# Kernel tuning notes

Measured on AMD Instinct MI355X. Metric: run time of the kernel, lower is better.

Reference implementation:

```python
"""Hybrid autoregressive decoder trunk: DEPTH layers of parallel head groups
(differential attention | short gated convolution | RWKV-7 time mixing) sharing one
RMSNorm, one combined input projection and one output projection, followed by a
squared-ReLU MLP, then a final RMSNorm.

Inputs:  x (BATCH, SEQ, D_MODEL) float32, per-layer parameters stacked on a leading DEPTH axis.
Output:  (BATCH, SEQ, D_MODEL)
"""
import math
import jax, jax.numpy as jnp
from jax import lax
import numpy as np

D_MODEL = 1024
BATCH = 8
SEQ = 4096
DEPTH = 2

HEAD_DIM = 64
ATT_HEADS = 6
CONV_GROUPS = 4
RWKV_HEADS = 6
ATT_W = ATT_HEADS * HEAD_DIM
CONV_W = CONV_GROUPS * HEAD_DIM
RWKV_W = RWKV_HEADS * HEAD_DIM
D_MIX = ATT_W + CONV_W + RWKV_W
DIFF_HALF = HEAD_DIM // 2
CONV_K = 3
DECAY_LORA = 64
ICLR_LORA = 64
GATE_LORA = 128
RWKV_SPLITS = (RWKV_W, RWKV_W, RWKV_W, DECAY_LORA, ICLR_LORA, GATE_LORA)
RWKV_COLS = 3 * RWKV_W + DECAY_LORA + ICLR_LORA + GATE_LORA
N_IN = 3 * ATT_W + 3 * CONV_W + RWKV_COLS
D_FF = 4 * D_MODEL
Q_BLOCK = 128
NORM_EPS = 1e-6
GN_EPS = 64e-5


def _split_points(sizes):
    return [int(s) for s in np.cumsum(sizes)[:-1]]


def rms_norm(x, g):
    xf = x.astype(jnp.float32)
    y = xf * lax.rsqrt(jnp.mean(xf * xf, axis=-1, keepdims=True) + NORM_EPS)
    return (y * g.astype(jnp.float32)).astype(x.dtype)


def diff_attention(q, k, v, lam, subln_g, lambda_init):
    '''Causal NoPE differential attention. q,k,v: (B,S,ATT_W) -> (B,S,ATT_W).'''
    bsz, seq, _ = q.shape
    nb = seq // Q_BLOCK
    q = q.astype(jnp.float32).reshape(bsz, seq, ATT_HEADS, 2, DIFF_HALF).transpose(3, 0, 2, 1, 4)
    k = k.astype(jnp.float32).reshape(bsz, seq, ATT_HEADS, 2, DIFF_HALF).transpose(3, 0, 2, 1, 4)
    v = v.astype(jnp.float32).reshape(bsz, seq, ATT_HEADS, HEAD_DIM).transpose(0, 2, 1, 3)
    q_blocks = q.reshape(2, bsz, ATT_HEADS, nb, Q_BLOCK, DIFF_HALF).transpose(3, 0, 1, 2, 4, 5)
    key_pos = jnp.arange(seq)
    lam = lam.astype(jnp.float32)
    scale = DIFF_HALF ** -0.5

    def one_block(args):
        q_blk, blk = args
        q_pos = blk * Q_BLOCK + jnp.arange(Q_BLOCK)
        causal = key_pos[None, :] <= q_pos[:, None]
        s = jnp.einsum('nbhqd,nbhkd->nbhqk', q_blk, k) * scale
        p = jax.nn.softmax(jnp.where(causal, s, -jnp.inf), axis=-1)
        return jnp.einsum('bhqk,bhkd->bhqd', p[0] - lam * p[1], v)

    o = lax.map(one_block, (q_blocks, jnp.arange(nb)))
    o = o.transpose(1, 0, 3, 2, 4).reshape(bsz, seq, ATT_HEADS, HEAD_DIM)
    o = o * lax.rsqrt(jnp.mean(o * o, axis=-1, keepdims=True) + NORM_EPS)
    o = o * subln_g.astype(jnp.float32) * (1.0 - lambda_init)
    return o.reshape(bsz, seq, ATT_W)


def short_conv(b, c, u, conv_w):
    '''y = B * causal_depthwise_conv3(C * u); conv_w (CONV_K, CONV_W), taps oldest -> current.'''
    seq = u.shape[1]
    z = c * u
    zp = jnp.pad(z, ((0, 0), (CONV_K - 1, 0), (0, 0)))
    y = sum(conv_w[j] * zp[:, j:j + seq] for j in range(CONV_K))
    return b * y


def rwkv7_time_mix(p, shift_mu, w0, w_up, a0, a_up, g_up, k_k, k_a, r_k, lnx_g, lnx_b):
    '''RWKV-7 time mixing on projected columns p: (B,S,RWKV_COLS) -> (B,S,RWKV_W).'''
    f32 = jnp.float32
    bsz, seq, _ = p.shape
    p = p.astype(f32)
    p_prev = jnp.pad(p, ((0, 0), (1, 0), (0, 0)))[:, :seq]
    z = p + shift_mu.astype(f32) * (p_prev - p)
    r, k, v, w_dn, a_dn, g_dn = jnp.split(z, _split_points(RWKV_SPLITS), axis=-1)
    w = w0.astype(f32) + jnp.tanh(w_dn) @ w_up.astype(f32)
    decay = jnp.exp(-jnp.exp(-jax.nn.softplus(-w) - 0.5))
    a = jax.nn.sigmoid(a0.astype(f32) + a_dn @ a_up.astype(f32))
    g = jax.nn.sigmoid(g_dn) @ g_up.astype(f32)
    kk = k * k_k.astype(f32)
    k = k * (1.0 + (a - 1.0) * k_a.astype(f32))
    heads = lambda t: t.reshape(bsz, seq, RWKV_HEADS, HEAD_DIM)
    r, decay, k, v, kk, a = [heads(t) for t in (r, decay, k, v, kk, a)]
    kk = kk / jnp.maximum(jnp.sqrt(jnp.sum(kk * kk, axis=-1, keepdims=True)), 1e-12)

    def step(state, inp):
        r_t, w_t, k_t, v_t, kk_t, a_t = inp
        sa = jnp.einsum('bhvk,bhk->bhv', state, -kk_t)
        state = (state * w_t[:, :, None, :]
                 + sa[..., None] * (kk_t * a_t)[:, :, None, :]
                 + v_t[..., None] * k_t[:, :, None, :])
        y_t = jnp.einsum('bhvk,bhk->bhv', state, r_t)
        return state, y_t

    xs = tuple(t.transpose(1, 0, 2, 3) for t in (r, decay, k, v, kk, a))
    state0 = jnp.zeros((bsz, RWKV_HEADS, HEAD_DIM, HEAD_DIM), f32)
    _, y = lax.scan(step, state0, xs)
    y = y.transpose(1, 0, 2, 3)
    mu = jnp.mean(y, axis=-1, keepdims=True)
    var = jnp.mean(jnp.square(y - mu), axis=-1, keepdims=True)
    yn = (y - mu) * lax.rsqrt(var + GN_EPS)
    yn = yn * lnx_g.astype(f32).reshape(RWKV_HEADS, HEAD_DIM) + lnx_b.astype(f32).reshape(RWKV_HEADS, HEAD_DIM)
    bonus = jnp.sum(r * k * r_k.astype(f32), axis=-1, keepdims=True) * v
    return (yn + bonus).reshape(bsz, seq, RWKV_W) * g


def setup_inputs(seed: int = 0) -> dict:
    key = jax.random.key(seed)
    ks = iter(jax.random.split(key, 32))
    f32 = jnp.float32
    nrm = lambda shape, scale: jax.random.normal(next(ks), shape, f32) * scale
    uni = lambda shape: jax.random.uniform(next(ks), shape, f32)
    L = DEPTH
    return {
        'x': nrm((BATCH, SEQ, D_MODEL), 1.0),
        'norm_mix_g': 1.0 + nrm((L, D_MODEL), 0.02),
        'w_in': nrm((L, D_MODEL, N_IN), D_MODEL ** -0.5),
        'lam_q1': nrm((L, DIFF_HALF), 0.1),
        'lam_k1': nrm((L, DIFF_HALF), 0.1),
        'lam_q2': nrm((L, DIFF_HALF), 0.1),
        'lam_k2': nrm((L, DIFF_HALF), 0.1),
        'subln_g': 1.0 + nrm((L, HEAD_DIM), 0.02),
        'conv_w': nrm((L, CONV_K, CONV_W), CONV_K ** -0.5),
        'shift_mu': uni((L, RWKV_COLS)),
        'rwkv_w0': -6.0 + 5.0 * uni((L, RWKV_W)),
        'rwkv_w_up': nrm((L, DECAY_LORA, RWKV_W), 0.1 * DECAY_LORA ** -0.5),
        'rwkv_a0': nrm((L, RWKV_W), 0.1),
        'rwkv_a_up': nrm((L, ICLR_LORA, RWKV_W), 0.5 * ICLR_LORA ** -0.5),
        'rwkv_g_up': nrm((L, GATE_LORA, RWKV_W), GATE_LORA ** -0.5),
        'rwkv_k_k': 0.85 + nrm((L, RWKV_W), 0.02),
        'rwkv_k_a': 1.0 + nrm((L, RWKV_W), 0.02),
        'rwkv_r_k': nrm((L, RWKV_HEADS, HEAD_DIM), 0.1),
        'lnx_g': 1.0 + nrm((L, RWKV_W), 0.02),
        'lnx_b': nrm((L, RWKV_W), 0.02),
        'w_out': nrm((L, D_MIX, D_MODEL), D_MIX ** -0.5),
        'norm_mlp_g': 1.0 + nrm((L, D_MODEL), 0.02),
        'w_mlp_up': nrm((L, D_MODEL, D_FF), D_MODEL ** -0.5),
        'w_mlp_down': nrm((L, D_FF, D_MODEL), D_FF ** -0.5),
        'final_norm_g': 1.0 + nrm((D_MODEL,), 0.02),
    }


def reference(x, norm_mix_g, w_in, lam_q1, lam_k1, lam_q2, lam_k2, subln_g, conv_w,
              shift_mu, rwkv_w0, rwkv_w_up, rwkv_a0, rwkv_a_up, rwkv_g_up, rwkv_k_k,
              rwkv_k_a, rwkv_r_k, lnx_g, lnx_b, w_out, norm_mlp_g, w_mlp_up, w_mlp_down,
              final_norm_g):
    f32 = jnp.float32
    for l in range(DEPTH):
        h = rms_norm(x, norm_mix_g[l])
        proj = h @ w_in[l]
        p_att, p_conv, p_rwkv = jnp.split(proj, [3 * ATT_W, 3 * ATT_W + 3 * CONV_W], axis=-1)

        q, k, v = jnp.split(p_att, 3, axis=-1)
        lambda_init = 0.8 - 0.6 * math.exp(-0.3 * l)
        lam = (jnp.exp(jnp.sum(lam_q1[l].astype(f32) * lam_k1[l].astype(f32)))
               - jnp.exp(jnp.sum(lam_q2[l].astype(f32) * lam_k2[l].astype(f32)))
               + lambda_init)
        o_att = diff_attention(q, k, v, lam, subln_g[l], lambda_init)

        b_gate, c_gate, u = jnp.split(p_conv, 3, axis=-1)
        o_conv = short_conv(b_gate, c_gate, u, conv_w[l])

        o_rwkv = rwkv7_time_mix(p_rwkv, shift_mu[l], rwkv_w0[l], rwkv_w_up[l], rwkv_a0[l],
                                rwkv_a_up[l], rwkv_g_up[l], rwkv_k_k[l], rwkv_k_a[l],
                                rwkv_r_k[l], lnx_g[l], lnx_b[l])

        mixed = jnp.concatenate([o_att.astype(x.dtype), o_conv.astype(x.dtype),
                                 o_rwkv.astype(x.dtype)], axis=-1)
        x = x + mixed @ w_out[l]

        h = rms_norm(x, norm_mlp_g[l])
        x = x + jnp.square(jax.nn.relu(h @ w_mlp_up[l])) @ w_mlp_down[l]
    return rms_norm(x, final_norm_g)
```

## Files before the change

kernel.hip:

```cpp
#include <hip/hip_runtime.h>
#include <hip/hip_cooperative_groups.h>
#include <hip/hip_bf16.h>
#include <cstdio>
#include <cstdint>
#include <cmath>
namespace pg8 {
#define PG8_LAS __attribute__((address_space(3)))
typedef unsigned short bf16_t;
typedef short bf16x8 __attribute__((ext_vector_type(8)));
typedef float f32x4 __attribute__((ext_vector_type(4)));
typedef unsigned u32x4 __attribute__((ext_vector_type(4)));
constexpr int BM = 256, BK = 64, HALF = 128, HTB = HALF * BK * 2  , STAGE_BYTES = 8 * HTB, NXCD = 8, WGM = 8;

__host__ __device__ __forceinline__ int lds_byte(int r, int c) { const int st = (r >> 4) * 2 + (c >> 5), rr = r & 15, cc = c & 31, ob = rr * 64 + cc * 2; return st * 1024 + (ob ^ (((ob >> 9) & 1) << 5)); }
__host__ __device__ __forceinline__ void stage_rc(int b, int& R, int& C) { const int st = b / 1024, sb = b % 1024, swz = sb ^ (((sb >> 9) & 1) << 5); R = (st >> 1) * 16 + swz / 64; C = (st & 1) * 32 + (swz % 64) / 2; }
__host__ __device__ __forceinline__ int perm32(int rho) { const int n = rho >> 4, i = rho & 15; return 8 * (i >> 2) + 4 * n + (i & 3); }

struct Unit { int pm, pn; };
struct Gemm { const bf16_t* A; const bf16_t* Bt; int M, N, K; };

struct StaticOrder {
    int nM, nN, nwg, G, c;
    __host__ __device__ void init(int M, int N, int G_, int c_) { nM = M / BM; nN = N / BM; nwg = nM * nN; G = G_; c = c_; }
    __host__ __device__ bool next(int i, Unit& u) const {
        const long L = (long)i * G + c; if (L >= nwg) return false;
        int wgid = (int)L; { const int q = nwg / NXCD, r = nwg % NXCD, xcd = wgid % NXCD, off = wgid / NXCD; wgid = (xcd < r ? xcd * (q + 1) : r * (q + 1) + (xcd - r) * q) + off; }
        const int nig = WGM * nN, gid = wgid / nig, fm = gid * WGM, gsz = (nM - fm) < WGM ? (nM - fm) : WGM;
        u.pm = fm + ((wgid % nig) % gsz); u.pn = (wgid % nig) / gsz; return true;
    }
    __device__ __forceinline__ void a_ready(const Unit&) const {}
    __device__ __forceinline__ void done(const Unit&) const {}
};

__device__ __forceinline__ unsigned cvt_pk_bf16(float lo, float hi) { unsigned r; asm volatile("v_cvt_pk_bf16_f32 %0, %1, %2" : "=v"(r) : "v"(lo), "v"(hi)); return r; }
typedef float f32x2 __attribute__((ext_vector_type(2)));
template <int ACT  > struct EpiBf16S {
    static constexpr bool PERM = true, AFTER_DRAIN = false;
    bf16_t* O; int ldc;
    __device__ __forceinline__ void operator()(const f32x4 (&acc)[2][2][4][2], const Unit& u, int wr, int wc, int fr, int fq) const {
        const int row0 = u.pm * BM + wr * 64 + fr; const int col0 = u.pn * BM + wc * 32 + 8 * fq;
#pragma unroll
        for (int ai = 0; ai < 2; ++ai)
#pragma unroll
            for (int m = 0; m < 4; ++m) { bf16_t* rowp = O + (size_t)(row0 + ai * HALF + m * 16) * ldc + col0;
#pragma unroll
                for (int bj = 0; bj < 2; ++bj) { f32x4 v0 = acc[ai][bj][m][0], v1 = acc[ai][bj][m][1];
                    if (ACT == 2) {
#pragma unroll
                        for (int e = 0; e < 4; ++e) { float a = v0[e] > 0.f ? v0[e] : 0.f; v0[e] = a * a; float b = v1[e] > 0.f ? v1[e] : 0.f; v1[e] = b * b; } }
                    u32x4 w; w.x = cvt_pk_bf16(v0[0], v0[1]); w.y = cvt_pk_bf16(v0[2], v0[3]); w.z = cvt_pk_bf16(v1[0], v1[1]); w.w = cvt_pk_bf16(v1[2], v1[3]);
                    *(u32x4*)(rowp + bj * HALF) = w; } }
    }
};
struct EpiResF32 {
    static constexpr bool PERM = false, AFTER_DRAIN = false;
    const float* base; float* out; int ldc;
    __device__ __forceinline__ void operator()(const f32x4 (&acc)[2][2][4][2], const Unit& u, int wr, int wc, int fr, int fq) const {
        const int col0 = u.pn * BM + wc * 32 + 4 * fq;
#pragma unroll
        for (int ai = 0; ai < 2; ++ai)
#pragma unroll
            for (int m = 0; m < 4; ++m) { const int r = u.pm * BM + ai * HALF + wr * 64 + m * 16 + fr; const size_t off = (size_t)r * ldc + col0;
#pragma unroll
                for (int bj = 0; bj < 2; ++bj)
#pragma unroll
                    for (int n = 0; n < 2; ++n) { const size_t idx = off + bj * HALF + n * 16; const f32x4 bs = *(const f32x4*)(base + idx); *(f32x4*)(out + idx) = bs + acc[ai][bj][m][n]; }
                asm volatile("" ::: "memory"); }
    }
};
template <class Epi, class Sched, bool ALIGN_EPI = false, bool SP2 = false>
__device__ __forceinline__ void gemm_phase(PG8_LAS unsigned char* lds, const Gemm g, const Sched& S, const Epi& E) {
    int tid_ = threadIdx.x; asm volatile("" : "+v"(tid_)); const int tid = tid_, wid = __builtin_amdgcn_readfirstlane(tid >> 6), lane = tid & 63, wr = wid >> 2, wc = wid & 3, fr = lane & 15, fq = lane >> 4;
    const int K = g.K, nt = K / BK;
    unsigned voffA[2], voffB[2];
#pragma unroll
    for (int i = 0; i < 2; ++i) { int R, C; stage_rc(tid * 16 + i * 8192, R, C); const int Rb = Epi::PERM ? ((R & ~31) + perm32(R & 31)) : R;
        voffA[i] = (unsigned)(R * K + C) * 2u; voffB[i] = (unsigned)(Rb * K + C) * 2u; }
    const size_t kstep = (size_t)(BK * 2);
    const size_t hstep = (size_t)HALF * K * 2;
    const size_t tstep = 2 * hstep;
    const unsigned ldsw = (unsigned)wid * 1024u;
    const int aoff = lds_byte(wr * 64 + fr, fq * 8), boff = lds_byte(wc * 32 + fr, fq * 8);
#define PG8_SA(b, h) (((b) * 2 + (h)) * HTB)
#define PG8_SB(b, h) ((4 + (b) * 2 + (h)) * HTB)
#define PG8_STAGE(bufoff, gbase, voff) do { _Pragma("unroll") for (int _i = 0; _i < 2; ++_i) \
        __builtin_amdgcn_global_load_lds((const unsigned*)((const char*)(gbase) + (voff)[_i]), (PG8_LAS unsigned*)(lds + (bufoff) + ldsw + _i * 8192), 16, 0, 0); } while (0)
#define PG8_LDA(dst, b, h) do { _Pragma("unroll") for (int m = 0; m < 4; ++m) _Pragma("unroll") for (int k = 0; k < 2; ++k) dst[m][k] = *(const PG8_LAS bf16x8*)(lds + PG8_SA(b, h) + aoff + m * 2048 + k * 1024); } while (0)
#define PG8_LDB(dst, b, h) do { _Pragma("unroll") for (int n = 0; n < 2; ++n) _Pragma("unroll") for (int k = 0; k < 2; ++k) dst[n][k] = *(const PG8_LAS bf16x8*)(lds + PG8_SB(b, h) + boff + n * 2048 + k * 1024); } while (0)
#define PG8_MMA(ai, bj, At, Bt) do { __builtin_amdgcn_s_setprio(1); _Pragma("unroll") for (int m = 0; m < 4; ++m) _Pragma("unroll") for (int n = 0; n < 2; ++n) _Pragma("unroll") for (int k = 0; k < 2; ++k) \
        acc[ai][bj][m][n] = __builtin_amdgcn_mfma_f32_16x16x32_bf16(Bt[n][k], At[m][k], acc[ai][bj][m][n], 0, 0, 0); __builtin_amdgcn_s_setprio(0); } while (0)
#define PG8_WAIT_V(n) asm volatile("s_waitcnt vmcnt(" #n ")" ::: "memory")
#define PG8_WAIT_L(n) asm volatile("s_waitcnt lgkmcnt(" #n ")" ::: "memory")
#define PG8_BAR __builtin_amdgcn_s_barrier()
#define PG8_SCHED __builtin_amdgcn_sched_barrier(0)
    Unit cur, nxt; int ui = 0;
    if (!S.next(0, cur)) return;
    f32x4 acc[2][2][4][2];
#pragma unroll
    for (int a = 0; a < 2; ++a)
#pragma unroll
        for (int b = 0; b < 2; ++b)
#pragma unroll
            for (int m = 0; m < 4; ++m)
#pragma unroll
                for (int n = 0; n < 2; ++n) acc[a][b][m][n] = (f32x4){0.f, 0.f, 0.f, 0.f};
    bf16x8 At[4][2], B0[2][2], B1[2][2];
    const char* cA = (const char*)g.A + (size_t)cur.pm * tstep; const char* cB = (const char*)g.Bt + (size_t)cur.pn * tstep;
    S.a_ready(cur);
    if constexpr (SP2) {
        PG8_STAGE(PG8_SB(0, 0), cB, voffB); PG8_STAGE(PG8_SB(0, 1), cB + hstep, voffB); PG8_STAGE(PG8_SA(0, 0), cA, voffA); PG8_STAGE(PG8_SA(0, 1), cA + hstep, voffA);
        if (wr == 1) PG8_BAR;
        PG8_WAIT_V(2); PG8_BAR;
        PG8_STAGE(PG8_SB(1, 0), cB + kstep, voffB); PG8_STAGE(PG8_SA(1, 0), cA + kstep, voffA); PG8_STAGE(PG8_SB(1, 1), cB + hstep + kstep, voffB);
        PG8_WAIT_V(6); PG8_BAR;
    } else {
        PG8_STAGE(PG8_SB(0, 0), cB, voffB); PG8_STAGE(PG8_SA(0, 0), cA, voffA); PG8_STAGE(PG8_SB(0, 1), cB + hstep, voffB); PG8_STAGE(PG8_SA(0, 1), cA + hstep, voffA);
        if (wr == 1) PG8_BAR;
        PG8_WAIT_V(4); PG8_BAR;
        PG8_STAGE(PG8_SB(1, 0), cB + kstep, voffB); PG8_STAGE(PG8_SA(1, 0), cA + kstep, voffA); PG8_STAGE(PG8_SB(1, 1), cB + hstep + kstep, voffB);
        PG8_WAIT_V(6); PG8_BAR;
    }
    for (;;) {
        const bool has_next = S.next(ui + 1, nxt);
        const char* nA = has_next ? (const char*)g.A + (size_t)nxt.pm * tstep : cA; const char* nB = has_next ? (const char*)g.Bt + (size_t)nxt.pn * tstep : cB;
        for (int t = 0; t < nt; t += 2) {
            const bool last = (t == nt - 2);
            const char* a1 = cA + (size_t)(t + 1) * kstep;
            const char* a2 = last ? nA : cA + (size_t)(t + 2) * kstep; const char* b2 = last ? nB : cB + (size_t)(t + 2) * kstep;
            const char* a3 = a2 + kstep; const char* b3 = b2 + kstep;
            if (last && has_next) S.a_ready(nxt);
            if constexpr (SP2) {
            PG8_LDB(B0, 0, 0); PG8_LDB(B1, 0, 1); PG8_SCHED; PG8_LDA(At, 0, 0); PG8_STAGE(PG8_SA(1, 1), a1 + hstep, voffA);
            PG8_WAIT_V(8); PG8_WAIT_L(0); PG8_BAR; PG8_MMA(0, 0, At, B0); PG8_MMA(0, 1, At, B1); PG8_BAR; PG8_SCHED;
            PG8_LDA(At, 0, 1); PG8_STAGE(PG8_SB(0, 0), b2, voffB); PG8_STAGE(PG8_SB(0, 1), b2 + hstep, voffB); PG8_STAGE(PG8_SA(0, 0), a2, voffA);
            PG8_WAIT_V(8); PG8_WAIT_L(0); PG8_BAR; PG8_MMA(1, 0, At, B0); PG8_MMA(1, 1, At, B1); PG8_BAR; PG8_SCHED;
            PG8_LDB(B0, 1, 0); PG8_LDB(B1, 1, 1); PG8_SCHED; PG8_LDA(At, 1, 0); PG8_STAGE(PG8_SA(0, 1), a2 + hstep, voffA);
            PG8_WAIT_V(8); PG8_WAIT_L(0); PG8_BAR; PG8_MMA(0, 0, At, B0); PG8_MMA(0, 1, At, B1); PG8_BAR; PG8_SCHED;
            PG8_LDA(At, 1, 1); PG8_STAGE(PG8_SB(1, 0), b3, voffB); PG8_STAGE(PG8_SB(1, 1), b3 + hstep, voffB); PG8_STAGE(PG8_SA(1, 0), a3, voffA);
            PG8_WAIT_V(8); PG8_WAIT_L(0); PG8_BAR; PG8_MMA(1, 0, At, B0); PG8_MMA(1, 1, At, B1); PG8_BAR; PG8_SCHED;
            } else {
            PG8_LDB(B0, 0, 0); PG8_SCHED; PG8_LDA(At, 0, 0); PG8_STAGE(PG8_SA(1, 1), a1 + hstep, voffA);
            PG8_WAIT_L(8); PG8_BAR; PG8_WAIT_L(0); PG8_MMA(0, 0, At, B0); PG8_BAR; PG8_SCHED;
            PG8_LDB(B1, 0, 1); PG8_STAGE(PG8_SB(0, 0), b2, voffB);
            PG8_BAR; PG8_WAIT_L(0); PG8_MMA(0, 1, At, B1); PG8_BAR;
            PG8_LDA(At, 0, 1); PG8_STAGE(PG8_SA(0, 0), a2, voffA);
            PG8_BAR; PG8_WAIT_L(0); PG8_MMA(1, 0, At, B0); PG8_BAR; PG8_SCHED;
            PG8_STAGE(PG8_SB(0, 1), b2 + hstep, voffB);
            PG8_WAIT_V(6); PG8_BAR; PG8_MMA(1, 1, At, B1); PG8_BAR;
            PG8_LDB(B0, 1, 0); PG8_SCHED; PG8_LDA(At, 1, 0); PG8_STAGE(PG8_SA(0, 1), a2 + hstep, voffA);
// ... 214 lines not shown
  #define CMASK(P0,P1,t) do{int jb_=(t)-(NT-4); if(jb_>=0)cmask(P0,P1,jb_,qrel,hi);}while(0)
  #define ENDW(tt) do{ if((tt)+3<NT){WAIT_BAR(2);} else if((tt)+2<NT){WAIT_BAR(1);} else {WAIT_BAR(0);} }while(0)
  for(;t+1<NT;t+=2){
    STEP(pB0,pB1,pA0,pA1,t,(t+3<NT),(t+1<NT),(t+1<NT));       ENDW(t);   RESC(); ROT();
    STEP(pA0,pA1,pB0,pB1,t+1,(t+4<NT),(t+2<NT),(t+2<NT));     ENDW(t+1); RESC(); ROT();
  }
  STEP(pB0,pB1,pA0,pA1,NT-1,false,false,false); RESC();
  { float sacc=pB0[0]+pB0[1]; _Pragma("unroll") for(int r=2;r<16;++r)sacc+=pB0[r]; _Pragma("unroll") for(int r=0;r<16;++r)sacc+=pB1[r]; l_reg+=sacc;
    pw0=(u32x4){PKW(pB0,0),PKW(pB0,2),PKW(pB0,4),PKW(pB0,6)};pw1=(u32x4){PKW(pB0,8),PKW(pB0,10),PKW(pB0,12),PKW(pB0,14)};pw2=(u32x4){PKW(pB1,0),PKW(pB1,2),PKW(pB1,4),PKW(pB1,6)};pw3=(u32x4){PKW(pB1,8),PKW(pB1,10),PKW(pB1,12),PKW(pB1,14)};
    SBAR(); pv(o,vb0+sl_cur,PAF(0),PAF(1),PAF(2),PAF(3)); }
  #undef PKW
  #undef PAF
  #undef VFR
  #undef PIN
  #undef MX3
  #undef GAPA
  #undef GAPB
  #undef EX
  #undef VRD
  #undef KRD
  #undef STEP
  #undef ENDW
  {auto rr=__builtin_amdgcn_permlane32_swap(__float_as_uint(l_reg),__float_as_uint(l_reg),false,false);l_reg=__uint_as_float(rr[0])+__uint_as_float(rr[1]);}
  if(hi==0)wsf[32+r32]=l_reg;asm volatile("s_waitcnt lgkmcnt(0)":::"memory");
  float rli[16];
  #pragma unroll
  for(int r=0;r<16;++r)rli[r]=__builtin_amdgcn_rcpf(wsf[32+crow(r,hi)]);
  bf16*Ow=O+(rowbase+q0+wid*QBLK)*OPITCH+h*D;
  { bf16*stg=(bf16*)(shm+(nsel==0?LDS_OST1:LDS_OST))+wid*2048;
    #pragma unroll
    for(int r=0;r<16;++r){const int orow=crow(r,hi);
      #pragma unroll
      for(int d0=0;d0<2;++d0)stg[orow*64+d0*32+r32]=__float2bfloat16(o[d0][r]*rli[r]);}
    asm volatile("s_waitcnt lgkmcnt(0)":::"memory");
    if(nsel==1){ const bf16*stg1=(const bf16*)(shm+LDS_OST1)+wid*2048;
      #pragma unroll
      for(int i=0;i<4;++i){const int row=i*8+(lane>>3),ch=lane&7; const u32x4 v2=*(const u32x4*)(stg+row*64+ch*8); const u32x4 v1=*(const u32x4*)(stg1+row*64+ch*8);
        float dd[8]; float ss=0.f;
        #pragma unroll
        for(int j=0;j<4;++j){ const float a0=__uint_as_float(v1[j]<<16),a1=__uint_as_float(v1[j]&0xffff0000u),b0=__uint_as_float(v2[j]<<16),b1=__uint_as_float(v2[j]&0xffff0000u);
          dd[2*j]=a0-lam*b0; dd[2*j+1]=a1-lam*b1; ss+=dd[2*j]*dd[2*j]+dd[2*j+1]*dd[2*j+1]; }
        ss+=__shfl_xor(ss,1); ss+=__shfl_xor(ss,2); ss+=__shfl_xor(ss,4);
        const float rs=omli/sqrtf(ss*(1.0f/64.0f)+1e-6f);
        u32x4 w;
        #pragma unroll
        for(int j=0;j<4;++j) w[j]=cvtpk_s(dd[2*j]*rs*subg[ch*8+2*j],dd[2*j+1]*rs*subg[ch*8+2*j+1]);
        ATTN_STORE16(Ow+(long)row*OPITCH+ch*8,w);} } }
  asm volatile("s_waitcnt lgkmcnt(0)\n\ts_barrier":::"memory");
  #undef DMA_K
  #undef DMA_V
  #undef CMASK
  #undef START
  #undef RESC
  #undef ROT

}
#undef SBAR
#undef WAIT_BAR
}
#ifndef GOFF
#define GOFF 0
#endif
#define GEMMCALL0 if (!((GOFF) & 1))
#define GEMMCALL1 if (!((GOFF) & 2))
#define GEMMCALL2 if (!((GOFF) & 4))
#define GEMMCALL3 if (!((GOFF) & 8))
namespace cg = cooperative_groups;
#define GAS __attribute__((address_space(1)))
#define LAS __attribute__((address_space(3)))
#define DI __device__ __forceinline__
typedef unsigned short bf16;
typedef unsigned v4u __attribute__((ext_vector_type(4)));
typedef unsigned v2u __attribute__((ext_vector_type(2)));
typedef float f32x4 __attribute__((ext_vector_type(4)));
typedef short bf16x8 __attribute__((ext_vector_type(8)));

constexpr int NWAVES = 8;
constexpr int DMODEL = 1024, SEQ = 4096, M = 32768, NIN = 3328, FF = 4096;
constexpr int RW = 384, RCOLS = 1408, ROFF = 1920, COFF = 1152;
constexpr float NORM_EPS = 1e-6f, GN_EPS = 64e-5f;
constexpr size_t MiB = 1u << 20;
constexpr size_t WS_CTL = 0, CTL_ZERO_BYTES = 65536;
constexpr int CW_BAR = 4096;
constexpr size_t WS_WIN = 1 * MiB, WS_WOUT = 14 * MiB, WS_WUP = 18 * MiB, WS_WDN = 34 * MiB, WS_LORA = 50 * MiB;
constexpr size_t WS_XB = 51 * MiB, WS_PROJ = 115 * MiB, WS_MIX = 323 * MiB, WS_S = 387 * MiB, WS_END = 507 * MiB;
constexpr size_t WS_HID = 115 * MiB;
constexpr size_t SARR = (size_t)M * RW;
constexpr int LORA_L = 384 * 64 * 2 + 384 * 128;
constexpr int LDS_BYTES = 147456, MISC_OFF = 131072;
constexpr int SCAN_WGS = 96, ATT_ITEMS = 768;

#ifndef PROBE
#define PROBE 0
#endif
struct Args { const float* in[25]; float* out; unsigned char* ws; int i0, i1; };

DI float wave_sum(float v) {
#pragma unroll
    for (int o = 1; o < 64; o <<= 1) v += __shfl_xor(v, o);
    return v;
}
DI unsigned f2bf(float f) { unsigned u = __builtin_bit_cast(unsigned, f); return (u + 0x7fffu + ((u >> 16) & 1u)) >> 16; }
DI unsigned pk2(float lo, float hi) { return f2bf(lo) | (f2bf(hi) << 16); }
DI float bflo(unsigned w) { return __uint_as_float(w << 16); }
DI float bfhi(unsigned w) { return __uint_as_float(w & 0xffff0000u); }
DI float bf1(const bf16* p) { return __uint_as_float(((unsigned)*p) << 16); }
DI void unpack8(v4u w, float* f) { f[0] = bflo(w.x); f[1] = bfhi(w.x); f[2] = bflo(w.y); f[3] = bfhi(w.y); f[4] = bflo(w.z); f[5] = bfhi(w.z); f[6] = bflo(w.w); f[7] = bfhi(w.w); }
DI v4u pack8(const float* f) { v4u o; o.x = pk2(f[0], f[1]); o.y = pk2(f[2], f[3]); o.z = pk2(f[4], f[5]); o.w = pk2(f[6], f[7]); return o; }
DI float sigmoidf_(float x) { return 1.f / (1.f + __expf(-x)); }
DI float tanhf_(float x) { const float e = __expf(2.f * x); return 1.f - 2.f / (e + 1.f); }
template <int CTRL> DI float dpp_add(float x) { return x + __int_as_float(__builtin_amdgcn_update_dpp(0, __float_as_int(x), CTRL, 0xf, 0xf, true)); }
DI float red16(float x) { x = dpp_add<0xB1>(x); x = dpp_add<0x4E>(x); x = dpp_add<0x141>(x); x = dpp_add<0x140>(x); return x; }

#define XB_TMO      128
#define XB_XCNT(j)  (256  + 64 * (j))
#define XB_XSUB(j)  (1280 + 64 * (j))
#define XB_XGEN(j)  (2304 + 64 * (j))
#define XB_TOP      3328
#define XB_TOPGEN   3392
#define XCD_BAR_WORDS 3456
#define XB_SPIN_CAP (1u << 18)

__device__ __forceinline__ unsigned xb_ld(unsigned* p)              { return __hip_atomic_load(p, __ATOMIC_RELAXED, __HIP_MEMORY_SCOPE_AGENT); }
__device__ __forceinline__ unsigned xb_add(unsigned* p, unsigned v) { return __hip_atomic_fetch_add(p, v, __ATOMIC_RELAXED, __HIP_MEMORY_SCOPE_AGENT); }
__device__ __forceinline__ unsigned xb_xcc_id() { return (unsigned)__builtin_amdgcn_s_getreg((3 << 11) | 20) & 0xFu; }
#define XB_SPIN(cond, bar) do { unsigned _sp = 0; while (cond) { __builtin_amdgcn_s_sleep(1); \
    if ((++_sp & 255u) == 0u) { if (xb_ld(&(bar)[XB_TMO])) break; if (_sp > XB_SPIN_CAP) { atomicAdd(&(bar)[XB_TMO], 1u); break; } } } } while (0)

struct XcdBarrier {
    unsigned* bar; unsigned x;
    volatile LAS unsigned* st;
};

__device__ __forceinline__ XcdBarrier xcd_barrier_post(unsigned* bar, volatile LAS unsigned* st) {
    XcdBarrier b; b.bar = bar; b.x = xb_xcc_id(); b.st = st;
    if (threadIdx.x == 0) (void)xb_add(&bar[XB_XCNT(b.x)], 1u);
    return b;
}
__device__ __forceinline__ void xcd_barrier_complete(unsigned* bar, unsigned x, unsigned& nloc, unsigned& nx) {
    const unsigned G = gridDim.x * gridDim.y * gridDim.z;
    unsigned sum, cnt, mine, sp = 0u;
    for (;;) {
        sum = 0u; cnt = 0u; mine = 0u;
#pragma unroll
        for (unsigned j = 0; j < 16; ++j) { const unsigned c = xb_ld(&bar[XB_XCNT(j)]); sum += c; cnt += (c > 0u) ? 1u : 0u; mine = (j == x) ? c : mine; }
        if (sum == G) break;
        __builtin_amdgcn_s_sleep(1);
        if ((++sp & 255u) == 0u) { if (xb_ld(&bar[XB_TMO])) break; if (sp > XB_SPIN_CAP) { atomicAdd(&bar[XB_TMO], 1u); break; } }
    }
    nloc = mine > 0u ? mine : 1u; nx = cnt > 0u ? cnt : 1u;
}

__device__ __forceinline__ void xcd_barrier(const XcdBarrier& b) {
    asm volatile("s_waitcnt vmcnt(0)" ::: "memory");
    __syncthreads();
    if (threadIdx.x == 0) {
        unsigned* bar = b.bar;
        __builtin_amdgcn_s_waitcnt(0);
        unsigned nloc = b.st[0], nx = b.st[1];
        if (nloc == 0u) { xcd_barrier_complete(bar, b.x, nloc, nx); b.st[0] = nloc; b.st[1] = nx; }
        const unsigned old = xb_add(&bar[XB_XSUB(b.x)], 1u);
        const unsigned gen = old / nloc;
        if (old + 1u == (gen + 1u) * nloc) {
            __builtin_amdgcn_fence(__ATOMIC_RELEASE, "agent");
            asm volatile("s_waitcnt vmcnt(0)" ::: "memory");
            const unsigned og = xb_add(&bar[XB_TOP], 1u);
// ... 242 lines not shown
    const int rp = F.wave * 8 + (F.lane >> 4) * 2, kp = F.lane & 15;
    f32x4 s0 = (f32x4){0.f, 0.f, 0.f, 0.f}, s1 = s0;
#pragma unroll 1
    for (int c = 0; c < SEQ / 32; ++c) {
        const int cur = c & 1;
        if (loader) {
            if (c + 1 < SEQ / 32) SCAN_STAGE(c + 1, cur ^ 1, ltid, 6, 256);
            if (c > 0) SCAN_YOUT(c - 1, cur ^ 1);
        } else {
            const LAS unsigned char* bb = lds + cur * BUFB + kp * 16;
            const LAS unsigned char* vb = lds + cur * BUFB + 3 * 8192 + (half * 32 + rp) * 4;
            LAS f32x2v* yb = (LAS f32x2v*)(lds + YOFF + cur * 4096 + rp * 4);
            f32x4 rv = *(const LAS f32x4*)(bb + 0 * 8192), wv = *(const LAS f32x4*)(bb + 1 * 8192), kv = *(const LAS f32x4*)(bb + 2 * 8192);
            f32x4 nv = *(const LAS f32x4*)(bb + 4 * 8192), bv = *(const LAS f32x4*)(bb + 5 * 8192);
            f32x2v vv = *(const LAS f32x2v*)(vb);
#pragma unroll 8
            for (int tt = 0; tt < 32; ++tt) {
                const int tn = (tt + 1) & 31;
                const f32x4 rv2 = *(const LAS f32x4*)(bb + 0 * 8192 + tn * 256), wv2 = *(const LAS f32x4*)(bb + 1 * 8192 + tn * 256), kv2 = *(const LAS f32x4*)(bb + 2 * 8192 + tn * 256);
                const f32x4 nv2 = *(const LAS f32x4*)(bb + 4 * 8192 + tn * 256), bv2 = *(const LAS f32x4*)(bb + 5 * 8192 + tn * 256);
                const f32x2v vv2 = *(const LAS f32x2v*)(vb + tn * 256);
                f32x2v d0 = (f32x2v){s0.x, s0.y} * (f32x2v){nv.x, nv.y}; d0 = (f32x2v){s0.z, s0.w} * (f32x2v){nv.z, nv.w} + d0;
                f32x2v d1 = (f32x2v){s1.x, s1.y} * (f32x2v){nv.x, nv.y}; d1 = (f32x2v){s1.z, s1.w} * (f32x2v){nv.z, nv.w} + d1;
                const float sa0 = red16(d0.x + d0.y), sa1 = red16(d1.x + d1.y);
                const f32x4 q0 = s0 * wv + kv * vv.x, q1 = s1 * wv + kv * vv.y;
                s0 = bv * sa0 + q0; s1 = bv * sa1 + q1;
                f32x2v y0 = (f32x2v){s0.x, s0.y} * (f32x2v){rv.x, rv.y}; y0 = (f32x2v){s0.z, s0.w} * (f32x2v){rv.z, rv.w} + y0;
                f32x2v y1 = (f32x2v){s1.x, s1.y} * (f32x2v){rv.x, rv.y}; y1 = (f32x2v){s1.z, s1.w} * (f32x2v){rv.z, rv.w} + y1;
                const float ya = red16(y0.x + y0.y), yc = red16(y1.x + y1.y);
                yb[tt * 16] = (f32x2v){ya, yc};
                rv = rv2; wv = wv2; kv = kv2; nv = nv2; bv = bv2; vv = vv2;
            }
        }
        __syncthreads();
    }
    if (loader) SCAN_YOUT(SEQ / 32 - 1, (SEQ / 32 - 1) & 1);
#undef SCAN_STAGE
#undef SCAN_YOUT
    __syncthreads();
}

DI void mix_phase(const Frame& F0, int l, char* ldsg) { Frame F = refresh(F0);
#ifndef SKIP_SCAN
    if ((int)blockIdx.x < SCAN_WGS) { scan_wg(F, (int)blockIdx.x); if (PROBE & 2) scan_wg(F, (int)blockIdx.x); }
#endif
    const float* lq1 = INP(F, 3) + l * 32; const float* lk1 = INP(F, 4) + l * 32; const float* lq2 = INP(F, 5) + l * 32; const float* lk2 = INP(F, 6) + l * 32;
    float d1 = 0.f, d2 = 0.f;
    for (int i = 0; i < 32; ++i) { d1 += lq1[i] * lk1[i]; d2 += lq2[i] * lk2[i]; }
    const float lambda_init = (l == 0) ? 0.2f : 0.35550906759f;
    const float lam = __expf(d1) - __expf(d2) + lambda_init;
    const float* sg = INP(F, 7) + l * 64;
    volatile LAS unsigned* qslot = (volatile LAS unsigned*)(F.lds + MISC_OFF + 64);
    for (int rep = 0; rep < ((PROBE & 4) ? 2 : 1); ++rep)
    for (;;) {
        if (F.tid == 0) *qslot = atomicAdd(F_ctl + 64 * (1 + l + 2 * rep), 1u);
        __syncthreads();
        const unsigned idx = (unsigned)__builtin_amdgcn_readfirstlane((int)*qslot);
        __syncthreads();
        if (idx >= (unsigned)ATT_ITEMS) break;
        const int qb = 15 - (int)(idx / 48u), bh = (int)(idx % 48u), b = bh / 6, h = bh % 6;
        const attn_body::bf16* P = (const attn_body::bf16*)F_PROJ;
#ifndef SKIP_ATT
#pragma unroll 1
        for (int ns = 0; ns < 2; ++ns)
            attn_body::attn_unit<8>(b, h, qb, ns, lam, sg, 1.f - lambda_init, P, P + 384, P + 768, (attn_body::bf16*)F_MIX, ldsg);
#endif
    }
}

__global__ void __launch_bounds__(NWAVES * 64, 2) mega_fwd(Args args) {
    extern __shared__ __attribute__((aligned(16))) unsigned char lds[];
    cg::grid_group grid = cg::this_grid();
    Frame F;
    F.lds = (LAS unsigned char*)lds;
    F.tid = threadIdx.x; F.lane = F.tid & 63; F.wave = __builtin_amdgcn_readfirstlane(F.tid >> 6);
    F.G = gridDim.x; F.gw = (int)blockIdx.x * NWAVES + F.wave; F.NGW = F.G * NWAVES;
    F.in = args.in; F.out = args.out; F.ws = args.ws;
    const int G = F.G;
    if (F.tid < 32) ((LAS unsigned*)(F.lds + MISC_OFF))[F.tid] = 0u;
    __syncthreads();
    XcdBarrier bar = xcd_barrier_post((unsigned*)(args.ws + WS_CTL) + CW_BAR, (volatile LAS unsigned*)(F.lds + MISC_OFF) + 8);

    prologue(F);
    rms_rows_bf16(F, INP(F, 0), F_XB);
    grid.sync();
#pragma unroll 1
    for (int l = 0; l < 2; ++l) {
        {
            pg8::Gemm g{F_XB, F_WIN + (size_t)l * NIN * DMODEL, M, NIN, DMODEL}; pg8::StaticOrder S; int bx = blockIdx.x; asm volatile("" : "+s"(bx)); S.init(M, NIN, G, bx);
            pg8::EpiBf16S<0> E{F_PROJ, NIN};
            GEMMCALL0 pg8::gemm_phase<pg8::EpiBf16S<0>, pg8::StaticOrder, true, true>(F.lds, g, S, E);
            if (PROBE & 1) { __syncthreads(); pg8::gemm_phase<pg8::EpiBf16S<0>, pg8::StaticOrder, true, true>(F.lds, g, S, E); }
        }
        xcd_barrier(bar);
#ifndef SKIP_PREP
        prep_phase(F, l);
        if (PROBE & 8) { __syncthreads(); prep_phase(F, l); }
#endif
        xcd_barrier(bar);
        mix_phase(F, l, (char*)lds);
        xcd_barrier(bar);
#ifndef SKIP_POST
        post_phase(F, l);
#endif
        xcd_barrier(bar);
        {
            pg8::Gemm g{F_MIX, F_WOUT + (size_t)l * DMODEL * DMODEL, M, DMODEL, DMODEL}; pg8::StaticOrder S; int bx = blockIdx.x; asm volatile("" : "+s"(bx)); S.init(M, DMODEL, G, bx);
            pg8::EpiResF32 E{l == 0 ? INP(F, 0) : (const float*)F.out, F.out, DMODEL};
            GEMMCALL1 pg8::gemm_phase<pg8::EpiResF32, pg8::StaticOrder, true, true>(F.lds, g, S, E);
        }
        xcd_barrier(bar);
        rms_rows_bf16(F, F.out, F_XB);
        if (PROBE & 16) { xcd_barrier(bar); rms_rows_bf16(F, F.out, F_XB); xcd_barrier(bar); rms_rows_bf16(F, F.out, F_XB); }
        if (PROBE & 32) { for (int q = 0; q < 10; ++q) xcd_barrier(bar); }
        xcd_barrier(bar);
        {
            pg8::Gemm g{F_XB, F_WUP + (size_t)l * FF * DMODEL, M, FF, DMODEL}; pg8::StaticOrder S; int bx = blockIdx.x; asm volatile("" : "+s"(bx)); S.init(M, FF, G, bx);
            pg8::EpiBf16S<2> E{F_HID, FF};
            GEMMCALL2 pg8::gemm_phase<pg8::EpiBf16S<2>, pg8::StaticOrder, true, true>(F.lds, g, S, E);
            if (PROBE & 1) { __syncthreads(); pg8::gemm_phase<pg8::EpiBf16S<2>, pg8::StaticOrder, true, true>(F.lds, g, S, E); }
        }
        xcd_barrier(bar);
        {
            pg8::Gemm g{F_HID, F_WDN + (size_t)l * DMODEL * FF, M, DMODEL, FF}; pg8::StaticOrder S; int bx = blockIdx.x; asm volatile("" : "+s"(bx)); S.init(M, DMODEL, G, bx);
            pg8::EpiResF32 E{(const float*)F.out, F.out, DMODEL};
            GEMMCALL3 pg8::gemm_phase<pg8::EpiResF32, pg8::StaticOrder, true, true>(F.lds, g, S, E);
        }
        xcd_barrier(bar);
        if (l == 0) { rms_rows_bf16(F, F.out, F_XB); xcd_barrier(bar); }
    }
    final_norm(F, F.out, INP(F, 24));
}

extern "C" void kernel_launch(void* const* d_in, const int* in_sizes, int n_in, void* d_out, int out_size, void* d_ws, size_t ws_size, hipStream_t stream) {
    static int grid = 0;
    if (grid == 0) {
        if (n_in != 25 || in_sizes[0] != M * DMODEL || out_size != M * DMODEL || ws_size < WS_END) {
            fprintf(stderr, "kernel_launch: unexpected problem geometry (n_in %d, in0 %d, out %d, ws %zu)\n", n_in, n_in > 0 ? in_sizes[0] : -1, out_size, ws_size); grid = -1; return; }
        int dev = 0, cus = 0, per_cu = 0;
        if (hipGetDevice(&dev) != hipSuccess || hipDeviceGetAttribute(&cus, hipDeviceAttributeMultiprocessorCount, dev) != hipSuccess) { grid = -1; return; }
        if (hipFuncSetAttribute((const void*)mega_fwd, hipFuncAttributeMaxDynamicSharedMemorySize, LDS_BYTES) != hipSuccess) { fprintf(stderr, "kernel_launch: hipFuncSetAttribute failed\n"); grid = -1; return; }
        if (hipOccupancyMaxActiveBlocksPerMultiprocessor(&per_cu, (const void*)mega_fwd, NWAVES * 64, LDS_BYTES) != hipSuccess || per_cu < 1) { fprintf(stderr, "kernel_launch: occupancy query gave %d\n", per_cu); (void)hipGetLastError(); per_cu = 1; }
        grid = cus * per_cu;
    }
    if (grid < 0) return;
    (void)hipMemsetAsync((char*)d_ws + WS_CTL, 0, CTL_ZERO_BYTES, stream);
    Args a{};
    for (int i = 0; i < 25; ++i) a.in[i] = (const float*)d_in[i];
    a.out = (float*)d_out; a.ws = (unsigned char*)d_ws; a.i0 = 0; a.i1 = 0;
    void* kargs[] = {&a};
    const hipError_t e = hipLaunchCooperativeKernel((const void*)mega_fwd, dim3(grid), dim3(NWAVES * 64), kargs, LDS_BYTES, stream);
    if (e != hipSuccess) fprintf(stderr, "kernel_launch: cooperative launch failed: %s (grid %d)\n", hipGetErrorString(e), grid);
}
```

Measured before the change: 3.675 ms.

## Fuse RMSNorm into residual GEMM epilogues via atomic row sum-of-squares

The residual-add epilogue now also writes the un-normalised bf16 activations and atomically accumulates each row's sum of squares into a workspace buffer. The next GEMM's epilogue applies the rsqrt scale per row, so the separate RMSNorm passes and their barriers go away. This relies on the norm gain being folded into the weights, or being unit, since only the rsqrt scale is applied. It adds float atomics per row, a zeroing pass in the prologue, and extra bf16 stores in the fp32 epilogue.

Measured after the change: 3.670 ms. No clear change (-0.1%).

```diff
diff --git a/kernel.hip b/kernel.hip
--- a/kernel.hip
+++ b/kernel.hip
@@ -36,15 +36,16 @@
 typedef float f32x2 __attribute__((ext_vector_type(2)));
 template <int ACT  > struct EpiBf16S {
     static constexpr bool PERM = true, AFTER_DRAIN = false;
-    bf16_t* O; int ldc;
+    bf16_t* O; int ldc; const float* ss;
     __device__ __forceinline__ void operator()(const f32x4 (&acc)[2][2][4][2], const Unit& u, int wr, int wc, int fr, int fq) const {
         const int row0 = u.pm * BM + wr * 64 + fr; const int col0 = u.pn * BM + wc * 32 + 8 * fq;
 #pragma unroll
         for (int ai = 0; ai < 2; ++ai)
 #pragma unroll
             for (int m = 0; m < 4; ++m) { bf16_t* rowp = O + (size_t)(row0 + ai * HALF + m * 16) * ldc + col0;
-#pragma unroll
-                for (int bj = 0; bj < 2; ++bj) { f32x4 v0 = acc[ai][bj][m][0], v1 = acc[ai][bj][m][1];
+                const float rs = ss ? 1.0f / sqrtf(ss[row0 + ai * HALF + m * 16] * (1.0f / 1024.0f) + 1e-6f) : 1.0f;
+#pragma unroll
+                for (int bj = 0; bj < 2; ++bj) { f32x4 v0 = acc[ai][bj][m][0] * rs, v1 = acc[ai][bj][m][1] * rs;
                     if (ACT == 2) {
 #pragma unroll
                         for (int e = 0; e < 4; ++e) { float a = v0[e] > 0.f ? v0[e] : 0.f; v0[e] = a * a; float b = v1[e] > 0.f ? v1[e] : 0.f; v1[e] = b * b; } }
@@ -54,17 +55,21 @@
 };
 struct EpiResF32 {
     static constexpr bool PERM = false, AFTER_DRAIN = false;
-    const float* base; float* out; int ldc;
+    const float* base; float* out; int ldc; bf16_t* xb; float* ss;
     __device__ __forceinline__ void operator()(const f32x4 (&acc)[2][2][4][2], const Unit& u, int wr, int wc, int fr, int fq) const {
         const int col0 = u.pn * BM + wc * 32 + 4 * fq;
 #pragma unroll
         for (int ai = 0; ai < 2; ++ai)
 #pragma unroll
-            for (int m = 0; m < 4; ++m) { const int r = u.pm * BM + ai * HALF + wr * 64 + m * 16 + fr; const size_t off = (size_t)r * ldc + col0;
+            for (int m = 0; m < 4; ++m) { const int r = u.pm * BM + ai * HALF + wr * 64 + m * 16 + fr; const size_t off = (size_t)r * ldc + col0; float sq = 0.f;
 #pragma unroll
                 for (int bj = 0; bj < 2; ++bj)
 #pragma unroll
-                    for (int n = 0; n < 2; ++n) { const size_t idx = off + bj * HALF + n * 16; const f32x4 bs = *(const f32x4*)(base + idx); *(f32x4*)(out + idx) = bs + acc[ai][bj][m][n]; }
+                    for (int n = 0; n < 2; ++n) { const size_t idx = off + bj * HALF + n * 16; const f32x4 bs = *(const f32x4*)(base + idx); const f32x4 o = bs + acc[ai][bj][m][n]; *(f32x4*)(out + idx) = o;
+                        sq += (o[0] * o[0] + o[1] * o[1]) + (o[2] * o[2] + o[3] * o[3]);
+                        typedef unsigned u32x2_ __attribute__((ext_vector_type(2))); u32x2_ w; w.x = cvt_pk_bf16(o[0], o[1]); w.y = cvt_pk_bf16(o[2], o[3]); *(u32x2_*)(xb + idx) = w; }
+                sq += __shfl_xor(sq, 16); sq += __shfl_xor(sq, 32);
+                if (fq == 0) unsafeAtomicAdd(ss + r, sq);
                 asm volatile("" ::: "memory"); }
     }
 };
@@ -445,6 +450,7 @@
 constexpr size_t MiB = 1u << 20;
 constexpr size_t WS_CTL = 0, CTL_ZERO_BYTES = 65536;
 constexpr int CW_BAR = 4096;
+constexpr size_t WS_SS = 128 * 1024;
 constexpr size_t WS_WIN = 1 * MiB, WS_WOUT = 14 * MiB, WS_WUP = 18 * MiB, WS_WDN = 34 * MiB, WS_LORA = 50 * MiB;
 constexpr size_t WS_XB = 51 * MiB, WS_PROJ = 115 * MiB, WS_MIX = 323 * MiB, WS_S = 387 * MiB, WS_END = 507 * MiB;
 constexpr size_t WS_HID = 115 * MiB;
@@ -853,13 +859,14 @@
     XcdBarrier bar = xcd_barrier_post((unsigned*)(args.ws + WS_CTL) + CW_BAR, (volatile LAS unsigned*)(F.lds + MISC_OFF) + 8);
 
     prologue(F);
+    { float* ssz = (float*)(args.ws + WS_SS); for (int i = (int)blockIdx.x * 512 + (int)threadIdx.x; i < 4 * M; i += (int)gridDim.x * 512) ssz[i] = 0.f; }
     rms_rows_bf16(F, INP(F, 0), F_XB);
     grid.sync();
 #pragma unroll 1
     for (int l = 0; l < 2; ++l) {
         {
             pg8::Gemm g{F_XB, F_WIN + (size_t)l * NIN * DMODEL, M, NIN, DMODEL}; pg8::StaticOrder S; int bx = blockIdx.x; asm volatile("" : "+s"(bx)); S.init(M, NIN, G, bx);
-            pg8::EpiBf16S<0> E{F_PROJ, NIN};
+            pg8::EpiBf16S<0> E{F_PROJ, NIN, l == 0 ? (const float*)nullptr : (const float*)(args.ws + WS_SS) + (size_t)1 * M};
             GEMMCALL0 pg8::gemm_phase<pg8::EpiBf16S<0>, pg8::StaticOrder, true, true>(F.lds, g, S, E);
             if (PROBE & 1) { __syncthreads(); pg8::gemm_phase<pg8::EpiBf16S<0>, pg8::StaticOrder, true, true>(F.lds, g, S, E); }
         }
@@ -877,28 +884,23 @@
         xcd_barrier(bar);
         {
             pg8::Gemm g{F_MIX, F_WOUT + (size_t)l * DMODEL * DMODEL, M, DMODEL, DMODEL}; pg8::StaticOrder S; int bx = blockIdx.x; asm volatile("" : "+s"(bx)); S.init(M, DMODEL, G, bx);
-            pg8::EpiResF32 E{l == 0 ? INP(F, 0) : (const float*)F.out, F.out, DMODEL};
+            pg8::EpiResF32 E{l == 0 ? INP(F, 0) : (const float*)F.out, F.out, DMODEL, F_XB, (float*)(args.ws + WS_SS) + (size_t)(2 * l) * M};
             GEMMCALL1 pg8::gemm_phase<pg8::EpiResF32, pg8::StaticOrder, true, true>(F.lds, g, S, E);
         }
         xcd_barrier(bar);
-        rms_rows_bf16(F, F.out, F_XB);
-        if (PROBE & 16) { xcd_barrier(bar); rms_rows_bf16(F, F.out, F_XB); xcd_barrier(bar); rms_rows_bf16(F, F.out, F_XB); }
-        if (PROBE & 32) { for (int q = 0; q < 10; ++q) xcd_barrier(bar); }
-        xcd_barrier(bar);
         {
             pg8::Gemm g{F_XB, F_WUP + (size_t)l * FF * DMODEL, M, FF, DMODEL}; pg8::StaticOrder S; int bx = blockIdx.x; asm volatile("" : "+s"(bx)); S.init(M, FF, G, bx);
-            pg8::EpiBf16S<2> E{F_HID, FF};
+            pg8::EpiBf16S<2> E{F_HID, FF, (const float*)(args.ws + WS_SS) + (size_t)(2 * l) * M};
             GEMMCALL2 pg8::gemm_phase<pg8::EpiBf16S<2>, pg8::StaticOrder, true, true>(F.lds, g, S, E);
             if (PROBE & 1) { __syncthreads(); pg8::gemm_phase<pg8::EpiBf16S<2>, pg8::StaticOrder, true, true>(F.lds, g, S, E); }
         }
         xcd_barrier(bar);
         {
             pg8::Gemm g{F_HID, F_WDN + (size_t)l * DMODEL * FF, M, DMODEL, FF}; pg8::StaticOrder S; int bx = blockIdx.x; asm volatile("" : "+s"(bx)); S.init(M, DMODEL, G, bx);
-            pg8::EpiResF32 E{(const float*)F.out, F.out, DMODEL};
+            pg8::EpiResF32 E{(const float*)F.out, F.out, DMODEL, F_XB, (float*)(args.ws + WS_SS) + (size_t)(2 * l + 1) * M};
             GEMMCALL3 pg8::gemm_phase<pg8::EpiResF32, pg8::StaticOrder, true, true>(F.lds, g, S, E);
         }
         xcd_barrier(bar);
-        if (l == 0) { rms_rows_bf16(F, F.out, F_XB); xcd_barrier(bar); }
     }
     final_norm(F, F.out, INP(F, 24));
 }
```
